# Kernel optimization log

Measured on AMD Instinct MI355X. Metric: run time of the kernel, lower is better.

The kernel has to match this reference:

```python
import math
import jax, jax.numpy as jnp
from jax import lax

D_MODEL = 1024
BATCH = 8
SEQ = 2048
DEPTH = 4
DEC_BATCH = 128
DEC_SEQ = 1
PAST_LEN = 16384

N_MIXERS = 3
LAYER_MIXER = tuple(i % N_MIXERS for i in range(DEPTH))
N_RET_LAYERS = LAYER_MIXER.count(0)
N_SSD_LAYERS = LAYER_MIXER.count(1)
N_HG_LAYERS = LAYER_MIXER.count(2)
EPS = 1e-6

RET_HEADS = D_MODEL // 256
RET_QK_DIM = D_MODEL // RET_HEADS
RET_V_DIM = 2 * RET_QK_DIM
RET_CHUNK = 128
ROPE_BASE = 10000.0

SSD_D_INNER = 2 * D_MODEL
SSD_HEAD_DIM = 64
SSD_HEADS = SSD_D_INNER // SSD_HEAD_DIM
SSD_GROUPS = 4
SSD_STATE = 128
SSD_CONV = 4
SSD_CONV_DIM = SSD_D_INNER + 2 * SSD_GROUPS * SSD_STATE
SSD_CHUNK = 128
DT_MIN = 0.001
DT_MAX = 0.1

HG_KEY_DIM = 128
HG_HEADS = D_MODEL // HG_KEY_DIM
HG_VAL_DIM = D_MODEL // HG_HEADS
HG_CHUNK = 64

D_FF = -(-8 * D_MODEL // (3 * 256)) * 256


def _rmsnorm(x, w=None):
    y = x * lax.rsqrt(jnp.mean(x * x, axis=-1, keepdims=True) + EPS)
    return y if w is None else y * w


def _rotary(x, pos):
    half = x.shape[-1] // 2
    inv = 1.0 / (ROPE_BASE ** (jnp.arange(half, dtype=jnp.float32) / half))
    ang = pos.astype(jnp.float32)[:, None] * inv[None, :]
    cos = jnp.cos(ang)[None, :, None, :]
    sin = jnp.sin(ang)[None, :, None, :]
    x1, x2 = x[..., :half], x[..., half:]
    return jnp.concatenate([x1 * cos - x2 * sin, x2 * cos + x1 * sin], axis=-1)


def _chunk_recurrence(q, k, v, log_a, h0, chunk):
    B, L = q.shape[0], q.shape[1]
    c = min(chunk, L)
    n = -(-L // c)
    pad = n * c - L

    def prep(t):
        t = t.astype(jnp.float32)
        if pad:
            t = jnp.pad(t, [(0, 0), (0, pad)] + [(0, 0)] * (t.ndim - 2))
        return jnp.moveaxis(t.reshape((B, n, c) + t.shape[2:]), 1, 0)

    qs, ks, vs, las = prep(q), prep(k), prep(v), prep(log_a)
    mask = jnp.tril(jnp.ones((c, c), dtype=bool))
    per_channel = log_a.ndim == 4

    def step(S, blk):
        qc, kc, vc, ac = blk
        cum = jnp.cumsum(ac, axis=1)
        tot = cum[:, -1]
        seg = cum[:, :, None] - cum[:, None]
        if per_channel:
            dec = jnp.exp(jnp.where(mask[None, :, :, None, None], seg, -jnp.inf))
            scores = jnp.einsum('bihk,bjhk,bijhk->bijh', qc, kc, dec)
            q_in = qc * jnp.exp(cum)
            k_out = kc * jnp.exp(tot[:, None] - cum)
            s_dec = jnp.exp(tot)[..., None]
        else:
            dec = jnp.exp(jnp.where(mask[None, :, :, None], seg, -jnp.inf))
            scores = jnp.einsum('bihk,bjhk->bijh', qc, kc) * dec
            q_in = qc * jnp.exp(cum)[..., None]
            k_out = kc * jnp.exp(tot[:, None] - cum)[..., None]
            s_dec = jnp.exp(tot)[..., None, None]
        o = jnp.einsum('bijh,bjhv->bihv', scores, vc) + jnp.einsum('bihk,bhkv->bihv', q_in, S)
        S = S * s_dec + jnp.einsum('bjhk,bjhv->bhkv', k_out, vc)
        return S, o

    S, o = lax.scan(step, h0.astype(jnp.float32), (qs, ks, vs, las))
    o = jnp.moveaxis(o, 0, 1).reshape((B, n * c) + o.shape[3:])[:, :L]
    return o, S


def _retention(h, pos, state, w_in, w_out):
    B, L, _ = h.shape
    qk = RET_HEADS * RET_QK_DIM
    vd = RET_HEADS * RET_V_DIM
    q, k, v, g = jnp.split(h @ w_in, [qk, 2 * qk, 2 * qk + vd], axis=-1)
    q = _rotary(q.reshape(B, L, RET_HEADS, RET_QK_DIM), pos)
    k = _rotary(k.reshape(B, L, RET_HEADS, RET_QK_DIM), pos) * (RET_QK_DIM ** -0.5)
    v = v.reshape(B, L, RET_HEADS, RET_V_DIM)
    log_gamma = jnp.log1p(-jnp.exp2(-5.0 - jnp.arange(RET_HEADS, dtype=jnp.float32)))
    log_a = jnp.broadcast_to(log_gamma, (B, L, RET_HEADS))
    o, new_state = _chunk_recurrence(q, k, v, log_a, state, RET_CHUNK)
    o = _rmsnorm(o).reshape(B, L, vd)
    return (jax.nn.silu(g) * o) @ w_out, new_state


def _ssd(h, state, conv_buf, w_in, conv_w, conv_b, dt_bias, a_log, d_skip, norm_w, w_out):
    B, L, _ = h.shape
    z, xbc, dt = jnp.split(h @ w_in, [SSD_D_INNER, SSD_D_INNER + SSD_CONV_DIM], axis=-1)
    xpad = jnp.concatenate([conv_buf.astype(jnp.float32), xbc], axis=1)
    conv = conv_b + sum(xpad[:, w:w + L] * conv_w[w] for w in range(SSD_CONV))
    new_buf = xpad[:, L:]
    xbc = jax.nn.silu(conv)
    gn = SSD_GROUPS * SSD_STATE
    xs, bm, cm = jnp.split(xbc, [SSD_D_INNER, SSD_D_INNER + gn], axis=-1)
    dt = jax.nn.softplus(dt + dt_bias)
    a = -jnp.exp(a_log.astype(jnp.float32))
    xs = xs.reshape(B, L, SSD_HEADS, SSD_HEAD_DIM)
    rep = SSD_HEADS // SSD_GROUPS
    bm = jnp.repeat(bm.reshape(B, L, SSD_GROUPS, SSD_STATE), rep, axis=2)
    cm = jnp.repeat(cm.reshape(B, L, SSD_GROUPS, SSD_STATE), rep, axis=2)
    y, new_state = _chunk_recurrence(cm, bm, xs * dt[..., None], dt * a, state, SSD_CHUNK)
    y = y + d_skip[:, None] * xs
    y = y.reshape(B, L, SSD_D_INNER) * jax.nn.silu(z)
    y = _rmsnorm(y.reshape(B, L, SSD_GROUPS, SSD_D_INNER // SSD_GROUPS)).reshape(B, L, SSD_D_INNER) * norm_w
    return y @ w_out, new_state, new_buf


def _hgrn2(h, state, lb, w_in, norm_w, w_out):
    B, L, _ = h.shape
    kd = HG_HEADS * HG_KEY_DIM
    vd = HG_HEADS * HG_VAL_DIM
    q, f, i, g = jnp.split(h @ w_in, [kd, 2 * kd, 2 * kd + vd], axis=-1)
    q = jax.nn.silu(q).reshape(B, L, HG_HEADS, HG_KEY_DIM) * (HG_KEY_DIM ** -0.5)
    f = lb + (1.0 - lb) * jax.nn.sigmoid(f)
    k = (1.0 - f).reshape(B, L, HG_HEADS, HG_KEY_DIM)
    log_a = jnp.log(f).reshape(B, L, HG_HEADS, HG_KEY_DIM)
    v = i.reshape(B, L, HG_HEADS, HG_VAL_DIM)
    o, new_state = _chunk_recurrence(q, k, v, log_a, state, HG_CHUNK)
    o = _rmsnorm(o, norm_w).reshape(B, L, vd) * jax.nn.silu(g)
    return o @ w_out, new_state


def _swiglu(h, w_in, w_out):
    gate, up = jnp.split(h @ w_in, 2, axis=-1)
    return (jax.nn.silu(gate) * up) @ w_out


def _trunk(x, c, pos0, h_ret, h_ssd, conv_buf, h_hg, p):
    B, L, _ = x.shape
    x = x.astype(jnp.float32)
    pos = pos0 + jnp.arange(L, dtype=jnp.int32)
    c_act = jax.nn.silu(c.astype(jnp.float32))
    lb = jnp.cumsum(jax.nn.softmax(p['hg_lb_logits'].astype(jnp.float32), axis=0), axis=0)
    lb = lb - lb[:1]
    new_ret, new_ssd, new_conv, new_hg = [], [], [], []
    for layer in range(DEPTH):
        mod = c_act @ p['w_ada'][layer] + p['b_ada'][layer]
        sh_m, sc_m, g_m, sh_f, sc_f, g_f = [m[:, None, :] for m in jnp.split(mod, 6, axis=-1)]
        h = _rmsnorm(x, p['norm_mix_pre'][layer]) * (1.0 + sc_m) + sh_m
        kind = LAYER_MIXER[layer]
        j = LAYER_MIXER[:layer].count(kind)
        if kind == 0:
            out, s = _retention(h, pos, h_ret[j], p['ret_w_in'][j], p['ret_w_out'][j])
            new_ret.append(s)
        elif kind == 1:
            out, s, buf = _ssd(h, h_ssd[j], conv_buf[j], p['ssd_w_in'][j], p['ssd_conv_w'][j],
                               p['ssd_conv_b'][j], p['ssd_dt_bias'][j], p['ssd_a_log'][j],
                               p['ssd_d'][j], p['ssd_norm'][j], p['ssd_w_out'][j])
            new_ssd.append(s)
            new_conv.append(buf)
        else:
            out, s = _hgrn2(h, h_hg[j], lb[layer], p['hg_w_in'][j], p['hg_norm'][j], p['hg_w_out'][j])
            new_hg.append(s)
        x = x + g_m * _rmsnorm(out, p['norm_mix_post'][layer])
        h = _rmsnorm(x, p['norm_ffn_pre'][layer]) * (1.0 + sc_f) + sh_f
        x = x + g_f * _rmsnorm(_swiglu(h, p['ffn_w_in'][layer], p['ffn_w_out'][layer]), p['norm_ffn_post'][layer])
    return x, jnp.stack(new_ret), jnp.stack(new_ssd), jnp.stack(new_conv), jnp.stack(new_hg)


def setup_inputs(seed: int = 0) -> dict:
    key = jax.random.key(seed)
    keys = iter(jax.random.split(key, 32))

    def nrm(shape, scale):
        return scale * jax.random.normal(next(keys), shape, jnp.float32)

    def gain(shape):
        return 1.0 + nrm(shape, 0.05)

    D = D_MODEL
    ret_in = 2 * RET_HEADS * RET_QK_DIM + 2 * RET_HEADS * RET_V_DIM
    ssd_in = 2 * SSD_D_INNER + 2 * SSD_GROUPS * SSD_STATE + SSD_HEADS
    hg_in = 2 * HG_HEADS * HG_KEY_DIM + 2 * HG_HEADS * HG_VAL_DIM
    dt = jnp.exp(jax.random.uniform(next(keys), (N_SSD_LAYERS, SSD_HEADS), jnp.float32,
                                    math.log(DT_MIN), math.log(DT_MAX)))
    a_log = jnp.log(jax.random.uniform(next(keys), (N_SSD_LAYERS, SSD_HEADS), jnp.float32, 1.0, 16.0))
    return {
        'x_prompt': nrm((BATCH, SEQ, D), 1.0),
        'x_sample': nrm((DEC_BATCH, DEC_SEQ, D), 1.0),
        'c_prompt': nrm((BATCH, D), 1.0),
        'c_sample': nrm((DEC_BATCH, D), 1.0),
        'state_ret': nrm((N_RET_LAYERS, DEC_BATCH, RET_HEADS, RET_QK_DIM, RET_V_DIM), 0.1),
        'state_ssd': nrm((N_SSD_LAYERS, DEC_BATCH, SSD_HEADS, SSD_STATE, SSD_HEAD_DIM), 0.1),
        'state_conv': nrm((N_SSD_LAYERS, DEC_BATCH, SSD_CONV - 1, SSD_CONV_DIM), 1.0),
        'state_hgrn': nrm((N_HG_LAYERS, DEC_BATCH, HG_HEADS, HG_KEY_DIM, HG_VAL_DIM), 0.3),
        'w_ada': nrm((DEPTH, D, 6 * D), 0.5 * D ** -0.5),
        'b_ada': nrm((DEPTH, 6 * D), 0.1),
        'norm_mix_pre': gain((DEPTH, D)),
        'norm_mix_post': gain((DEPTH, D)),
        'norm_ffn_pre': gain((DEPTH, D)),
        'norm_ffn_post': gain((DEPTH, D)),
        'ret_w_in': nrm((N_RET_LAYERS, D, ret_in), D ** -0.5),
        'ret_w_out': nrm((N_RET_LAYERS, RET_HEADS * RET_V_DIM, D), (RET_HEADS * RET_V_DIM) ** -0.5),
        'ssd_w_in': nrm((N_SSD_LAYERS, D, ssd_in), D ** -0.5),
        'ssd_conv_w': nrm((N_SSD_LAYERS, SSD_CONV, SSD_CONV_DIM), SSD_CONV ** -0.5),
        'ssd_conv_b': nrm((N_SSD_LAYERS, SSD_CONV_DIM), 0.02),
        'ssd_dt_bias': dt + jnp.log(-jnp.expm1(-dt)),
        'ssd_a_log': a_log,
        'ssd_d': gain((N_SSD_LAYERS, SSD_HEADS)),
        'ssd_norm': gain((N_SSD_LAYERS, SSD_D_INNER)),
        'ssd_w_out': nrm((N_SSD_LAYERS, SSD_D_INNER, D), SSD_D_INNER ** -0.5),
        'hg_w_in': nrm((N_HG_LAYERS, D, hg_in), D ** -0.5),
        'hg_lb_logits': nrm((DEPTH, HG_HEADS * HG_KEY_DIM), 1.0),
# ... rest of the reference not shown
```

## Files before the change

### kernel.hip

```cpp
#include <hip/hip_runtime.h>
#include <cstdio>
#include <cstdint>
namespace pg8 {
#define PG8_LAS __attribute__((address_space(3)))
typedef unsigned short bf16_t;
typedef short bf16x8 __attribute__((ext_vector_type(8)));
typedef float f32x4 __attribute__((ext_vector_type(4)));
typedef unsigned u32x4 __attribute__((ext_vector_type(4)));
constexpr int BM = 256, BK = 64, HALF = 128, HTB = HALF * BK * 2  , STAGE_BYTES = 8 * HTB, NXCD = 8, WGM = 8;

__host__ __device__ __forceinline__ int lds_byte(int r, int c) { const int st = (r >> 4) * 2 + (c >> 5), rr = r & 15, cc = c & 31, ob = rr * 64 + cc * 2; return st * 1024 + (ob ^ (((ob >> 9) & 1) << 5)); }
__host__ __device__ __forceinline__ void stage_rc(int b, int& R, int& C) { const int st = b / 1024, sb = b % 1024, swz = sb ^ (((sb >> 9) & 1) << 5); R = (st >> 1) * 16 + swz / 64; C = (st & 1) * 32 + (swz % 64) / 2; }
__host__ __device__ __forceinline__ int perm32(int rho) { const int n = rho >> 4, i = rho & 15; return 8 * (i >> 2) + 4 * n + (i & 3); }

struct Unit { int pm, pn; };
struct Gemm { const bf16_t* A; const bf16_t* Bt; int M, N, K; };

struct StaticOrder {
    int nM, nN, nwg, G, c;
    __host__ __device__ void init(int M, int N, int G_, int c_) { nM = M / BM; nN = N / BM; nwg = nM * nN; G = G_; c = c_; }
    __host__ __device__ bool next(int i, Unit& u) const {
        const long L = (long)i * G + c; if (L >= nwg) return false;
        int wgid = (int)L; { const int q = nwg / NXCD, r = nwg % NXCD, xcd = wgid % NXCD, off = wgid / NXCD; wgid = (xcd < r ? xcd * (q + 1) : r * (q + 1) + (xcd - r) * q) + off; }
        const int nig = WGM * nN, gid = wgid / nig, fm = gid * WGM, gsz = (nM - fm) < WGM ? (nM - fm) : WGM;
// ... 335 lines not shown
            bf16* dst = SG + (size_t)row * 2048 + (pn - 16) * 256 + ch; st8bf(dst, silu4(a0), silu4(a1)); st8bf(dst + 128, silu4(b0), silu4(b1));
        }
    }
};
struct EmitSsdIn {
    bf16 *SZ, *XBC;
    __device__ __forceinline__ void emit(int row, int ca, int cb, const f32x4 a0, const f32x4 a1, const f32x4 b0, const f32x4 b1) const {
        const int pn = ca >> 8, ch = ca & 255;
        if (pn < 8) { bf16* dst = SZ + (size_t)row * 2048 + pn * 256 + ch; st8bf(dst, silu4(a0), silu4(a1)); st8bf(dst + 128, silu4(b0), silu4(b1)); }
        else { bf16* dst = XBC + (size_t)row * 3072 + (pn - 8) * 256 + ch; st8bf(dst, a0, a1); st8bf(dst + 128, b0, b1); }
    }
};
struct EmitDt {
    float* DT;
    __device__ __forceinline__ void emit(int row, int ca, int cb, const f32x4 a0, const f32x4 a1, const f32x4 b0, const f32x4 b1) const {
        float* d = DT + (size_t)row * 32; *(GAS f32x4*)(d + (ca - SSD_INM)) = a0; *(GAS f32x4*)(d + (ca - SSD_INM) + 4) = a1; *(GAS f32x4*)(d + (cb - SSD_INM)) = b0; *(GAS f32x4*)(d + (cb - SSD_INM) + 4) = b1;
    }
};
struct EmitHgIn {
    bf16 *HQ, *HV, *HSG; float* LA; const float* lb;
    __device__ __forceinline__ f32x4 logf4(const f32x4 x, const float* l) const { f32x4 r;
#pragma unroll
        for (int e = 0; e < 4; ++e) { const float b = l[e]; r[e] = logf(b + (1.f - b) * sigmoidf_(x[e])); } return r; }
    __device__ __forceinline__ void emit(int row, int ca, int cb, const f32x4 a0, const f32x4 a1, const f32x4 b0, const f32x4 b1) const {
        const int pn = ca >> 8, ch = ca & 255;
        if (pn < 4) { bf16* dst = HQ + (size_t)row * 1024 + pn * 256 + ch; const float s = 0.08838834764831845f; st8bf(dst, silu4(a0) * s, silu4(a1) * s); st8bf(dst + 128, silu4(b0) * s, silu4(b1) * s); }
        else if (pn < 8) { const int col = (pn - 4) * 256 + ch; float* dst = LA + (size_t)row * 1024 + col;
            *(GAS f32x4*)dst = logf4(a0, lb + col); *(GAS f32x4*)(dst + 4) = logf4(a1, lb + col + 4); *(GAS f32x4*)(dst + 128) = logf4(b0, lb + col + 128); *(GAS f32x4*)(dst + 132) = logf4(b1, lb + col + 132); }
        else if (pn < 12) { bf16* dst = HV + (size_t)row * 1024 + (pn - 8) * 256 + ch; st8bf(dst, a0, a1); st8bf(dst + 128, b0, b1); }
        else { bf16* dst = HSG + (size_t)row * 1024 + (pn - 12) * 256 + ch; st8bf(dst, silu4(a0), silu4(a1)); st8bf(dst + 128, silu4(b0), silu4(b1)); }
    }
};
struct EmitOut {
    bf16* OUT;
    __device__ __forceinline__ void emit(int row, int ca, int cb, const f32x4 a0, const f32x4 a1, const f32x4 b0, const f32x4 b1) const {
        bf16* dst = OUT + (size_t)row * 1024; st8bf(dst + ca, a0, a1); st8bf(dst + cb, b0, b1);
    }
};
struct EmitFfnIn {
    bf16* ACT;
    __device__ __forceinline__ void emit(int row, int ca, int cb, const f32x4 a0, const f32x4 a1, const f32x4 b0, const f32x4 b1) const {
        bf16* dst = ACT + (size_t)row * DFF + (ca >> 8) * 128 + (ca & 255); st8bf(dst, silu4(a0) * b0, silu4(a1) * b1);
    }
};
struct EmitMod {
    float* MOD; const float* bias;
    __device__ __forceinline__ void emit(int row, int ca, int cb, const f32x4 a0, const f32x4 a1, const f32x4 b0, const f32x4 b1) const {
        float* d = MOD + (size_t)row * NMODALL;
        *(GAS f32x4*)(d + ca) = a0 + *(const GAS f32x4*)(bias + ca); *(GAS f32x4*)(d + ca + 4) = a1 + *(const GAS f32x4*)(bias + ca + 4);
        *(GAS f32x4*)(d + cb) = b0 + *(const GAS f32x4*)(bias + cb); *(GAS f32x4*)(d + cb + 4) = b1 + *(const GAS f32x4*)(bias + cb + 4);
    }
};

template <class Fn>
__device__ __forceinline__ void skinny_gemm(Frame& F, const bf16* A, int K, int nrg, int rowbase, const bf16* Bt, int ncu, bool dtmode, const Fn& f, int wg0) {
    const int w = F.wave, lane = F.lane, fr = lane & 15, fq = lane >> 4, KW = K >> 3;
    LAS float* red = (LAS float*)F.lds;
    const int nun = nrg * ncu;
    int first = (F.vcu - wg0) % F.G; if (first < 0) first += F.G;
    for (int u = first; u < nun; u += F.G) {
        const int rg = u / ncu, cu = u - rg * ncu;
        int ca, cb; if (dtmode) { ca = SSD_INM; cb = SSD_INM + 16; } else { ca = 256 * (cu >> 3) + 16 * (cu & 7); cb = ca + 128; }
        const bf16* ap = A + (size_t)(rg * 128 + fr) * K + w * KW + fq * 8;
        const bf16* bpa = Bt + (size_t)(ca + fr) * K + w * KW + fq * 8;
        const bf16* bpb = Bt + (size_t)(cb + fr) * K + w * KW + fq * 8;
        f32x4 acc[8][2];
#pragma unroll
        for (int mt = 0; mt < 8; ++mt) { acc[mt][0] = (f32x4){0.f, 0.f, 0.f, 0.f}; acc[mt][1] = (f32x4){0.f, 0.f, 0.f, 0.f}; }
        for (int k0 = 0; k0 < KW; k0 += 32) {
            const bf16x8 b0 = *(const GAS bf16x8*)(bpa + k0), b1 = *(const GAS bf16x8*)(bpb + k0);
            bf16x8 a[8];
#pragma unroll
            for (int mt = 0; mt < 8; ++mt) a[mt] = *(const GAS bf16x8*)(ap + (size_t)mt * 16 * K + k0);
#pragma unroll
            for (int mt = 0; mt < 8; ++mt) { acc[mt][0] = MFMA16(a[mt], b0, acc[mt][0]); acc[mt][1] = MFMA16(a[mt], b1, acc[mt][1]); }
        }
        __syncthreads();
#pragma unroll
        for (int mt = 0; mt < 8; ++mt)
#pragma unroll
            for (int nt = 0; nt < 2; ++nt)
#pragma unroll
                for (int r = 0; r < 4; ++r) red[(w * 128 + mt * 16 + fq * 4 + r) * 33 + nt * 16 + fr] = acc[mt][nt][r];
        __syncthreads();
        if (F.tid < 256) {
            const int row = F.tid >> 1, hf = F.tid & 1;
            float va[8], vb[8];
#pragma unroll
            for (int e = 0; e < 8; ++e) { va[e] = 0.f; vb[e] = 0.f; }
#pragma unroll
            for (int ww = 0; ww < 8; ++ww) { const LAS float* p = red + (ww * 128 + row) * 33 + hf * 8;
#pragma unroll
                for (int e = 0; e < 8; ++e) { va[e] += p[e]; vb[e] += p[16 + e]; } }
            f.emit(rowbase + rg * 128 + row, ca + hf * 8, cb + hf * 8, (f32x4){va[0], va[1], va[2], va[3]}, (f32x4){va[4], va[5], va[6], va[7]}, (f32x4){vb[0], vb[1], vb[2], vb[3]}, (f32x4){vb[4], vb[5], vb[6], vb[7]});
        }
    }
    __syncthreads();
}
static_assert(8 * 128 * 33 * 4 <= SCR_BYTES, "skinny reduction buffer");

__device__ __forceinline__ int cond_of_row(int row) { return row < MPR ? (row >> 11) : (BP + row - MPR); }
template <int MODE>
__device__ __forceinline__ void resnorm_phase(Frame& F, const float* xp, const float* xs, float* X, const bf16* Y, bf16* H, const float* MOD,
                                              const float* wpost, int goff, const float* wpre, int shoff, int scoff) {
    const int gw = F.vcu * NWAVES + F.wave, NGW = F.G * NWAVES, lane = F.lane;
    for (int row = gw; row < MT; row += NGW) {
        const float* modr = MOD + (size_t)cond_of_row(row) * NMODALL;
        f32x4 x[4];
        if (MODE == 0) {
            const float* src = row < MPR ? xp + (size_t)row * D : xs + (size_t)(row - MPR) * D;
#pragma unroll
            for (int j = 0; j < 4; ++j) x[j] = *(const GAS f32x4*)(src + 4 * lane + 256 * j);
        } else {
            f32x4 y[4]; float ss = 0.f;
#pragma unroll
            for (int j = 0; j < 4; ++j) { x[j] = *(const GAS f32x4*)(X + (size_t)row * D + 4 * lane + 256 * j);
                const v2u yw = *(const GAS v2u*)(Y + (size_t)row * D + 4 * lane + 256 * j);
                y[j] = (f32x4){bflo(yw.x), bfhi(yw.x), bflo(yw.y), bfhi(yw.y)};
                ss += (y[j][0] * y[j][0] + y[j][1] * y[j][1]) + (y[j][2] * y[j][2] + y[j][3] * y[j][3]); }
            const float r1 = rsqrtf(wave_sum(ss) * (1.f / D) + EPS);
#pragma unroll
            for (int j = 0; j < 4; ++j) { const f32x4 g = *(const GAS f32x4*)(modr + goff + 4 * lane + 256 * j), wp = *(const GAS f32x4*)(wpost + 4 * lane + 256 * j);
                x[j] = x[j] + g * (y[j] * r1) * wp; }
        }
#pragma unroll
        for (int j = 0; j < 4; ++j) *(GAS f32x4*)(X + (size_t)row * D + 4 * lane + 256 * j) = x[j];
        if (MODE != 2) {
            float s2 = 0.f;
#pragma unroll
            for (int j = 0; j < 4; ++j) s2 += (x[j][0] * x[j][0] + x[j][1] * x[j][1]) + (x[j][2] * x[j][2] + x[j][3] * x[j][3]);
            const float r2 = rsqrtf(wave_sum(s2) * (1.f / D) + EPS);
#pragma unroll
            for (int j = 0; j < 4; ++j) { const int c = 4 * lane + 256 * j;
                const f32x4 wp = *(const GAS f32x4*)(wpre + c), sc = *(const GAS f32x4*)(modr + scoff + c), sh = *(const GAS f32x4*)(modr + shoff + c);
                const f32x4 h = (x[j] * r2) * wp * (sc + 1.f) + sh;
                *(GAS v2u*)(H + (size_t)row * D + c) = pack4v(h); }
        }
    }
}
template <int MIX>
__device__ __forceinline__ void gatenorm_phase(Frame& F, const bf16* RO, const bf16* GATE, bf16* GO, const float* nw) {
    const int gw = F.vcu * NWAVES + F.wave, NGW = F.G * NWAVES, lane = F.lane;
    constexpr int W = (MIX == 2) ? 1024 : 2048, NJ = W / 512;
    for (int row = gw; row < MT; row += NGW) {
        float u[NJ][8], r[NJ];
#pragma unroll
        for (int j = 0; j < NJ; ++j) {
            const int c = 8 * lane + 512 * j;
            float o[8], g[8];
            unpack8(*(const GAS v4u*)(RO + (size_t)row * W + c), o); unpack8(*(const GAS v4u*)(GATE + (size_t)row * W + c), g);
            float ss = 0.f;
#pragma unroll
// ... 327 lines not shown
    }
    rec_store_state<CfHg>(F, S, st_out + ((size_t)(b * 8 + h) * 128) * 128 + vs * 32, 128);
}
__device__ __forceinline__ void hg_sample_items(Frame& F, const bf16* HQ, const float* LA, const bf16* HV, bf16* RO, const float* st_in, float* st_out) {
    const int gw = F.vcu * NWAVES + F.wave, NGW = F.G * NWAVES, lane = F.lane;
    LAS float* scr = (LAS float*)(F.lds + F.wave * 2048);
    __syncthreads();
    for (int item = gw; item < MS * 16; item += NGW) {
        const int bs = item >> 4, h = (item >> 1) & 7, vh = item & 1; const size_t rb = (size_t)(MPR + bs) * 1024 + h * 128;
        asm volatile("" ::: "memory");
#pragma unroll
        for (int r = 0; r < 2; ++r) { const int kk = lane + 64 * r; scr[kk] = __expf(LA[rb + kk]); scr[128 + kk] = bf2f(HQ[rb + kk]); }
        LDS_WAIT();
        const int v4 = (lane & 15) * 4, kq = lane >> 4;
        const v2u iw = *(const GAS v2u*)(HV + rb + vh * 64 + v4);
        const f32x4 iv = (f32x4){bflo(iw.x), bfhi(iw.x), bflo(iw.y), bfhi(iw.y)};
        const float* sin = st_in + ((size_t)(bs * 8 + h) * 128) * 128 + vh * 64 + v4; float* sout = st_out + ((size_t)(bs * 8 + h) * 128) * 128 + vh * 64 + v4;
        f32x4 o = (f32x4){0.f, 0.f, 0.f, 0.f};
#pragma unroll 8
        for (int i = 0; i < 32; ++i) { const int kk = 4 * i + kq; const float f = scr[kk];
            f32x4 s = __builtin_nontemporal_load((const GAS f32x4*)(sin + (size_t)kk * 128));
            s = s * f + iv * (1.f - f);
            __builtin_nontemporal_store(s, (GAS f32x4*)(sout + (size_t)kk * 128));
            o = o + s * scr[128 + kk]; }
#pragma unroll
        for (int e = 0; e < 4; ++e) { o[e] += __shfl_xor(o[e], 16); o[e] += __shfl_xor(o[e], 32); }
        if (lane < 16) *(GAS v2u*)(RO + rb + vh * 64 + v4) = pack4v(o);
        LDS_WAIT();
    }
    __syncthreads();
}

__device__ __forceinline__ void p0_transpose_item(const float* W, int K, int N, bf16* WT, LAS float* scr, int item, int lane, bool inter) {
    const int nblk = N / 32, kb = item / nblk, nb = item - kb * nblk, k0 = 64 * kb, n0 = 32 * nb;
    int s0 = n0; if (inter) { const int t = n0 >> 8, j = n0 & 255; s0 = j < 128 ? 128 * t + j : DFF + 128 * t + (j - 128); }
#pragma unroll 8
    for (int i = 0; i < 32; ++i) { const int kk = 2 * i + (lane >> 5); scr[kk * 33 + (lane & 31)] = W[(size_t)(k0 + kk) * N + s0 + (lane & 31)]; }
    LDS_WAIT(); asm volatile("" ::: "memory");
    const int c = lane & 7;
#pragma unroll
    for (int j = 0; j < 4; ++j) { const int n = (lane >> 3) + 8 * j; const LAS float* s = scr + (8 * c) * 33 + n;
        v4u o; o.x = cvt_pk_bf16(s[0 * 33], s[1 * 33]); o.y = cvt_pk_bf16(s[2 * 33], s[3 * 33]); o.z = cvt_pk_bf16(s[4 * 33], s[5 * 33]); o.w = cvt_pk_bf16(s[6 * 33], s[7 * 33]);
        *(GAS v4u*)(WT + (size_t)(n0 + n) * K + k0 + 8 * c) = o; }
    LDS_WAIT(); asm volatile("" ::: "memory");
}
__device__ __forceinline__ void p0_matrix(Frame& F, const float* W, int K, int N, bf16* WT, bool inter, int& itbase) {
    const int gw = F.vcu * NWAVES + F.wave, NGW = F.G * NWAVES, nit = (K / 64) * (N / 32);
    LAS float* scr = (LAS float*)(F.lds + F.wave * 16384);
    int first = (gw - itbase) % NGW; if (first < 0) first += NGW;
    for (int it = first; it < nit; it += NGW) p0_transpose_item(W, K, N, WT, scr, it, F.lane, inter);
    itbase += nit;
}

struct Args { const float* in[30]; float* out; unsigned char* ws; int ph_lo, ph_hi; };
enum { I_XP = 0, I_XS, I_CP, I_CS, I_SRET, I_SSSD, I_SCONV, I_SHG, I_WADA, I_BADA, I_NMPRE, I_NMPOST, I_NFPRE, I_NFPOST, I_RETIN, I_RETOUT, I_SSDIN, I_CONVW, I_CONVB, I_DTB, I_ALOG, I_SSDD,
       I_SSDNORM, I_SSDOUT, I_HGIN, I_HGLB, I_HGNORM, I_HGOUT, I_FFNIN, I_FFNOUT };
constexpr int N_PHASES = 3 + 8 * 4;

__global__ void __launch_bounds__(NWAVES * 64, 2) mk_fwd(Args args) {
    extern __shared__ __attribute__((aligned(16))) unsigned char lds_raw[];
    Frame F;
    F.lds = (LAS unsigned char*)lds_raw;
    F.tid = threadIdx.x; F.lane = F.tid & 63; F.wave = __builtin_amdgcn_readfirstlane(F.tid >> 6);
    F.G = gridDim.x; { const int bx = blockIdx.x; F.vcu = (F.G % 8 == 0) ? (bx % 8) * (F.G / 8) + bx / 8 : bx; }
    unsigned char* ws = args.ws;
    gu32* ctl = (gu32*)(ws + WS_CTL);
    for (int u = F.tid; u < (LDS_BYTES - LDSCTL_OFF) / 4; u += NWAVES * 64) ((LAS unsigned*)(F.lds + LDSCTL_OFF))[u] = 0u;
    __syncthreads();
    XcdBarrier bar; bar.bar = (unsigned*)(ctl + CW_BAR); bar.x = 0; bar.st = nullptr;
    if (MK_N_LAUNCHES == 1) bar = xcd_barrier_post((unsigned*)(ctl + CW_BAR), (volatile LAS unsigned*)(F.lds + LDSCTL_OFF) + 8);
    const int lo = args.ph_lo, hi = args.ph_hi;
#define IN(k) (lo <= (k) && (k) < hi)
#define SEAM(k) do { if (IN((k) + 1)) xcd_barrier(bar); } while (0)
#define INP(i) (args.in[i])
    float* const out = args.out;
    float* const X = out + O_Y;
    bf16* const Hb = (bf16*)(ws + WS_H); bf16* const RO = (bf16*)(ws + WS_RO); bf16* const GO = (bf16*)(ws + WS_GO); bf16* const OUTB = (bf16*)(ws + WS_OUT); bf16* const ACT = (bf16*)(ws + WS_ACT);
    float* const MOD = (float*)(ws + WS_MOD); float* const LB = (float*)(ws + WS_LB);
    bf16* const CACT = (bf16*)(ws + WS_CACT);
    bf16* const WADA = (bf16*)(ws + WS_WADA);
    unsigned char* const PJ = ws + WS_PROJ;

    if (IN(0)) {
        int itb = 0;
#pragma unroll 1
        for (int l = 0; l < 4; ++l) p0_matrix(F, INP(I_WADA) + (size_t)l * D * NMOD, D, NMOD, WADA + (size_t)l * NMOD * D, false, itb);
#pragma unroll 1
        for (int j = 0; j < 2; ++j) p0_matrix(F, INP(I_RETIN) + (size_t)j * D * RET_IN, D, RET_IN, (bf16*)(ws + WS_WRETIN) + (size_t)j * RET_IN * D, false, itb);
#pragma unroll 1
        for (int j = 0; j < 2; ++j) p0_matrix(F, INP(I_RETOUT) + (size_t)j * 2048 * D, 2048, D, (bf16*)(ws + WS_WRETOUT) + (size_t)j * D * 2048, false, itb);
        p0_matrix(F, INP(I_SSDIN), D, SSD_IN, (bf16*)(ws + WS_WSSDIN), false, itb);
        p0_matrix(F, INP(I_SSDOUT), 2048, D, (bf16*)(ws + WS_WSSDOUT), false, itb);
        p0_matrix(F, INP(I_HGIN), D, HG_IN, (bf16*)(ws + WS_WHGIN), false, itb);
        p0_matrix(F, INP(I_HGOUT), D, D, (bf16*)(ws + WS_WHGOUT), false, itb);
#pragma unroll 1
        for (int l = 0; l < 4; ++l) p0_matrix(F, INP(I_FFNIN) + (size_t)l * D * FFN_IN, D, FFN_IN, (bf16*)(ws + WS_WFFNIN) + (size_t)l * FFN_IN * D, true, itb);
#pragma unroll 1
        for (int l = 0; l < 4; ++l) p0_matrix(F, INP(I_FFNOUT) + (size_t)l * DFF * D, DFF, D, (bf16*)(ws + WS_WFFNOUT) + (size_t)l * D * DFF, false, itb);
        for (int idx = F.vcu * 512 + F.tid; idx < 256 * 128; idx += F.G * 512) { const int row = idx >> 7, c8 = (idx & 127) * 8; v4u o = (v4u){0u, 0u, 0u, 0u};
            if (row < NCOND) { const float* src = row < BP ? INP(I_CP) + (size_t)row * D : INP(I_CS) + (size_t)(row - BP) * D;
                const f32x4 a = *(const GAS f32x4*)(src + c8), b = *(const GAS f32x4*)(src + c8 + 4); o = pack8v(silu4(a), silu4(b)); }
            *(GAS v4u*)(CACT + (size_t)row * D + c8) = o; }
        for (int idx = F.vcu * 512 + F.tid; idx < 1024; idx += F.G * 512) { const float* lg = INP(I_HGLB);
            const float l0 = lg[idx], l1 = lg[1024 + idx], l2 = lg[2048 + idx], l3 = lg[3072 + idx], m = fmaxf(fmaxf(l0, l1), fmaxf(l2, l3));
            const float e0 = expf(l0 - m), e1 = expf(l1 - m), e2 = expf(l2 - m), e3 = expf(l3 - m); LB[idx] = (e1 + e2) / ((e0 + e1) + (e2 + e3)); }
        SEAM(0);
    }
    if (IN(1)) {
        const EmitMod E{MOD, INP(I_BADA)};
        skinny_gemm(F, CACT, D, 2, 0, WADA, (NMODALL / 256) * 8, false, E, 0);
        SEAM(1);
    }
    if (IN(2)) {
        resnorm_phase<0>(F, INP(I_XP), INP(I_XS), X, nullptr, Hb, MOD, nullptr, 0, INP(I_NMPRE), 0 * NMOD + 0 * D, 0 * NMOD + 1 * D);
        SEAM(2);
    }

#define MAIN_GEMM(EmitT, eobj, Aptr, Btptr, N_, K_) do { pg8::Gemm g_{(const pg8::bf16_t*)(Aptr), (const pg8::bf16_t*)(Btptr), MPR, (N_), (K_)}; pg8::StaticOrder S_; S_.init(MPR, (N_), F.G, (int)blockIdx.x); \
        const EpiGen<EmitT> E_{eobj}; pg8::gemm_phase<EpiGen<EmitT>, pg8::StaticOrder, PG8_ALIGN, PG8_SP2>(F.lds, g_, S_, E_); } while (0)
#define FFN_BLOCK(L, pb, LASTL) do { \
    if (IN((pb) + 4)) { resnorm_phase<1>(F, nullptr, nullptr, X, OUTB, Hb, MOD, INP(I_NMPOST) + (L) * D, (L) * NMOD + 2 * D, INP(I_NFPRE) + (L) * D, (L) * NMOD + 3 * D, (L) * NMOD + 4 * D); SEAM((pb) + 4); } \
    if (IN((pb) + 5)) { const bf16* wt_ = (const bf16*)(ws + WS_WFFNIN) + (size_t)(L) * FFN_IN * D; const EmitFfnIn e_{ACT}; \
        MAIN_GEMM(EmitFfnIn, e_, Hb, wt_, FFN_IN, D); skinny_gemm(F, Hb + (size_t)MPR * D, D, 1, MPR, wt_, (FFN_IN / 256) * 8, false, e_, 0); SEAM((pb) + 5); } \
    if (IN((pb) + 6)) { const bf16* wt_ = (const bf16*)(ws + WS_WFFNOUT) + (size_t)(L) * D * DFF; const EmitOut e_{OUTB}; \
        MAIN_GEMM(EmitOut, e_, ACT, wt_, D, DFF); skinny_gemm(F, ACT + (size_t)MPR * DFF, DFF, 1, MPR, wt_, (D / 256) * 8, false, e_, 0); SEAM((pb) + 6); } \
    if (IN((pb) + 7)) { if (LASTL) resnorm_phase<2>(F, nullptr, nullptr, X, OUTB, Hb, MOD, INP(I_NFPOST) + (L) * D, (L) * NMOD + 5 * D, nullptr, 0, 0); \
        else resnorm_phase<1>(F, nullptr, nullptr, X, OUTB, Hb, MOD, INP(I_NFPOST) + (L) * D, (L) * NMOD + 5 * D, INP(I_NMPRE) + ((L) + 1) * D, ((L) + 1) * NMOD + 0 * D, ((L) + 1) * NMOD + 1 * D); \
        if (!(LASTL)) SEAM((pb) + 7); } } while (0)
#define OUT_PROJ(pb, wt, K_) do { if (IN((pb) + 3)) { const EmitOut e_{OUTB}; MAIN_GEMM(EmitOut, e_, GO, (wt), D, (K_)); skinny_gemm(F, GO + (size_t)MPR * (K_), (K_), 1, MPR, (wt), (D / 256) * 8, false, e_, 0); SEAM((pb) + 3); } } while (0)
#define RET_LAYER(L, J, pb) do { \
    bf16* const Qp_ = (bf16*)(PJ + PJ_RET_Q); bf16* const Kp_ = (bf16*)(PJ + PJ_RET_K); bf16* const Vp_ = (bf16*)(PJ + PJ_RET_V); bf16* const SGp_ = (bf16*)(PJ + PJ_RET_SG); \
    if (IN((pb) + 0)) { const bf16* wt_ = (const bf16*)(ws + WS_WRETIN) + (size_t)(J) * RET_IN * D; const EmitRetIn e_{Qp_, Kp_, Vp_, SGp_}; \
        MAIN_GEMM(EmitRetIn, e_, Hb, wt_, RET_IN, D); skinny_gemm(F, Hb + (size_t)MPR * D, D, 1, MPR, wt_, (RET_IN / 256) * 8, false, e_, 0); SEAM((pb) + 0); } \
    if (IN((pb) + 1)) { for (int item = F.vcu; item < 256; item += F.G) ret_prompt_item(F, item, Qp_, Kp_, Vp_, RO, out + O_RETP + (size_t)(J) * 8 * 4 * 256 * 512); \
        ret_sample_items(F, Qp_, Kp_, Vp_, RO, INP(I_SRET) + (size_t)(J) * 128 * 4 * 256 * 512, out + O_RETS + (size_t)(J) * 128 * 4 * 256 * 512); SEAM((pb) + 1); } \
    if (IN((pb) + 2)) { gatenorm_phase<0>(F, RO, SGp_, GO, nullptr); SEAM((pb) + 2); } \
    OUT_PROJ(pb, (const bf16*)(ws + WS_WRETOUT) + (size_t)(J) * D * 2048, 2048); \
    } while (0)

    RET_LAYER(0, 0, 3);
    FFN_BLOCK(0, 3, false);
    {
        constexpr int pb = 11;
        bf16* const SZ_ = (bf16*)(PJ + PJ_SSD_SZ); bf16* const XBC_ = (bf16*)(PJ + PJ_SSD_XBC); float* const DT_ = (float*)(PJ + PJ_SSD_DT);
        if (IN(pb + 0)) { const bf16* wt_ = (const bf16*)(ws + WS_WSSDIN); const EmitSsdIn e_{SZ_, XBC_}; const EmitDt ed_{DT_};
            MAIN_GEMM(EmitSsdIn, e_, Hb, wt_, SSD_INM, D);
            skinny_gemm(F, Hb + (size_t)MPR * D, D, 1, MPR, wt_, (SSD_INM / 256) * 8, false, e_, 0);
            skinny_gemm(F, Hb, D, MT / 128, 0, wt_, 1, true, ed_, 160);
            SEAM(pb + 0); }
        if (IN(pb + 1)) {
            for (int item = F.vcu; item < 256; item += F.G) ssd_prompt_item(F, item, XBC_, DT_, RO, out + O_SSDP, INP(I_CONVW), INP(I_CONVB), INP(I_DTB), INP(I_ALOG), INP(I_SSDD));
            ssd_sample_items(F, XBC_, DT_, RO, INP(I_SSSD), out + O_SSDS, INP(I_SCONV), INP(I_CONVW), INP(I_CONVB), INP(I_DTB), INP(I_ALOG), INP(I_SSDD));
            ssd_conv_out(F, XBC_, INP(I_SCONV), out + O_CONVP, out + O_CONVS);
            SEAM(pb + 1); }
        if (IN(pb + 2)) { gatenorm_phase<1>(F, RO, SZ_, GO, INP(I_SSDNORM)); SEAM(pb + 2); }
        OUT_PROJ(pb, (const bf16*)(ws + WS_WSSDOUT), 2048);
    }
    FFN_BLOCK(1, 11, false);
    {
        constexpr int pb = 19;
        bf16* const HQ_ = (bf16*)(PJ + PJ_HG_Q); float* const LA_ = (float*)(PJ + PJ_HG_LA); bf16* const HV_ = (bf16*)(PJ + PJ_HG_V); bf16* const HSG_ = (bf16*)(PJ + PJ_HG_SG);
        if (IN(pb + 0)) { const bf16* wt_ = (const bf16*)(ws + WS_WHGIN); const EmitHgIn e_{HQ_, HV_, HSG_, LA_, LB};
            MAIN_GEMM(EmitHgIn, e_, Hb, wt_, HG_IN, D); skinny_gemm(F, Hb + (size_t)MPR * D, D, 1, MPR, wt_, (HG_IN / 256) * 8, false, e_, 0); SEAM(pb + 0); }
        if (IN(pb + 1)) {
            for (int item = F.vcu; item < 256; item += F.G) hg_prompt_item(F, item, HQ_, LA_, HV_, RO, out + O_HGP);
            hg_sample_items(F, HQ_, LA_, HV_, RO, INP(I_SHG), out + O_HGS);
            SEAM(pb + 1); }
        if (IN(pb + 2)) { gatenorm_phase<2>(F, RO, HSG_, GO, INP(I_HGNORM)); SEAM(pb + 2); }
        OUT_PROJ(pb, (const bf16*)(ws + WS_WHGOUT), 1024);
    }
    FFN_BLOCK(2, 19, false);
    RET_LAYER(3, 1, 27);
    FFN_BLOCK(3, 27, true);
#undef IN
#undef SEAM
}

extern "C" void kernel_launch(void* const* d_in, const int* in_sizes, int n_in, void* d_out, int out_size, void* d_ws, size_t ws_size, hipStream_t stream) {
    static int grid = 0;
    if (grid == 0) {
        if (n_in != 30 || (size_t)out_size != O_END || ws_size < WS_END) { fprintf(stderr, "kernel_launch: unexpected shapes (n_in %d out %d ws %zu)\n", n_in, out_size, ws_size); grid = -1; return; }
        int dev = 0, cus = 0, per_cu = 0;
        if (hipGetDevice(&dev) != hipSuccess || hipDeviceGetAttribute(&cus, hipDeviceAttributeMultiprocessorCount, dev) != hipSuccess) { grid = -1; return; }
        if (hipFuncSetAttribute((const void*)mk_fwd, hipFuncAttributeMaxDynamicSharedMemorySize, LDS_BYTES) != hipSuccess) { fprintf(stderr, "kernel_launch: hipFuncSetAttribute failed\n"); grid = -1; return; }
        if (hipOccupancyMaxActiveBlocksPerMultiprocessor(&per_cu, (const void*)mk_fwd, NWAVES * 64, LDS_BYTES) != hipSuccess || per_cu < 1) { fprintf(stderr, "kernel_launch: occupancy query says %d\n", per_cu); }
        (void)hipGetLastError();
        grid = cus;
    }
    if (grid < 0) return;
    if (hipMemsetAsync((char*)d_ws + WS_CTL, 0, CTL_ZERO_BYTES, stream) != hipSuccess) { fprintf(stderr, "kernel_launch: memset failed\n"); return; }
    Args a{};
    for (int i = 0; i < 30; ++i) a.in[i] = (const float*)d_in[i];
    a.out = (float*)d_out; a.ws = (unsigned char*)d_ws;
#if MK_N_LAUNCHES == 1
    a.ph_lo = 0; a.ph_hi = N_PHASES;
    hipLaunchKernelGGL(mk_fwd, dim3(grid), dim3(NWAVES * 64), LDS_BYTES, stream, a);
#else
    for (int p = 0; p < N_PHASES; ++p) { a.ph_lo = p; a.ph_hi = p + 1; hipLaunchKernelGGL(mk_fwd, dim3(grid), dim3(NWAVES * 64), LDS_BYTES, stream, a); }
#endif
    const hipError_t le = hipPeekAtLastError();
    if (le != hipSuccess) fprintf(stderr, "kernel_launch: launch failed: %s\n", hipGetErrorName(le));
}
```

Baseline: 4.058 ms.

## Retile skinny decode GEMMs with row-count masking, prefetch, and swizzled reduction

New measurement: 3.967 ms. 2.2% less time.

```diff
diff --git a/kernel.hip b/kernel.hip
--- a/kernel.hip
+++ b/kernel.hip
@@ -411,52 +411,59 @@
     }
 };
 
-template <class Fn>
-__device__ __forceinline__ void skinny_gemm(Frame& F, const bf16* A, int K, int nrg, int rowbase, const bf16* Bt, int ncu, bool dtmode, const Fn& f, int wg0) {
-    const int w = F.wave, lane = F.lane, fr = lane & 15, fq = lane >> 4, KW = K >> 3;
-    LAS float* red = (LAS float*)F.lds;
-    const int nun = nrg * ncu;
-    int first = (F.vcu - wg0) % F.G; if (first < 0) first += F.G;
-    for (int u = first; u < nun; u += F.G) {
+template <int NMT, class Fn>
+__device__ __forceinline__ void skinny_gemm(Frame& F, const bf16* A, int K, int nrg, int nrows, int rowbase, const bf16* Bt, int ncu, bool dtmode, const Fn& f, int wg0, int span) {
+    const int w = F.wave, lane = F.lane, fr = lane & 15, fq = lane >> 4, KW = K >> 3, nsteps = KW >> 5;
+    constexpr int R = NMT * 16;
+    LAS unsigned char* red = F.lds;
+    const int nun = nrg * ncu, me = (int)blockIdx.x - wg0;
+    if (me >= 0 && me < span) {
+    for (int u = me; u < nun; u += span) {
         const int rg = u / ncu, cu = u - rg * ncu;
         int ca, cb; if (dtmode) { ca = SSD_INM; cb = SSD_INM + 16; } else { ca = 256 * (cu >> 3) + 16 * (cu & 7); cb = ca + 128; }
-        const bf16* ap = A + (size_t)(rg * 128 + fr) * K + w * KW + fq * 8;
+        int nact = (nrows - rg * R + 15) >> 4; nact = nact > NMT ? NMT : nact;
+        const bf16* ap = A + (size_t)(rg * R + fr) * K + w * KW + fq * 8;
         const bf16* bpa = Bt + (size_t)(ca + fr) * K + w * KW + fq * 8;
         const bf16* bpb = Bt + (size_t)(cb + fr) * K + w * KW + fq * 8;
-        f32x4 acc[8][2];
-#pragma unroll
-        for (int mt = 0; mt < 8; ++mt) { acc[mt][0] = (f32x4){0.f, 0.f, 0.f, 0.f}; acc[mt][1] = (f32x4){0.f, 0.f, 0.f, 0.f}; }
-        for (int k0 = 0; k0 < KW; k0 += 32) {
-            const bf16x8 b0 = *(const GAS bf16x8*)(bpa + k0), b1 = *(const GAS bf16x8*)(bpb + k0);
-            bf16x8 a[8];
-#pragma unroll
-            for (int mt = 0; mt < 8; ++mt) a[mt] = *(const GAS bf16x8*)(ap + (size_t)mt * 16 * K + k0);
-#pragma unroll
-            for (int mt = 0; mt < 8; ++mt) { acc[mt][0] = MFMA16(a[mt], b0, acc[mt][0]); acc[mt][1] = MFMA16(a[mt], b1, acc[mt][1]); }
+        f32x4 acc[NMT][2];
+#pragma unroll
+        for (int mt = 0; mt < NMT; ++mt) { acc[mt][0] = (f32x4){0.f, 0.f, 0.f, 0.f}; acc[mt][1] = (f32x4){0.f, 0.f, 0.f, 0.f}; }
+        bf16x8 ca_[NMT], cb0, cb1, na_[NMT], nb0, nb1;
+        cb0 = *(const GAS bf16x8*)(bpa); cb1 = *(const GAS bf16x8*)(bpb);
+#pragma unroll
+        for (int mt = 0; mt < NMT; ++mt) { ca_[mt] = (bf16x8){0, 0, 0, 0, 0, 0, 0, 0}; if (mt < nact) ca_[mt] = *(const GAS bf16x8*)(ap + (size_t)mt * 16 * K); }
+#pragma unroll 2
+        for (int s = 0; s < nsteps; ++s) {
+            const int k1 = (s + 1 < nsteps ? s + 1 : s) * 32;
+            nb0 = *(const GAS bf16x8*)(bpa + k1); nb1 = *(const GAS bf16x8*)(bpb + k1);
+#pragma unroll
+            for (int mt = 0; mt < NMT; ++mt) { na_[mt] = ca_[mt]; if (mt < nact) na_[mt] = *(const GAS bf16x8*)(ap + (size_t)mt * 16 * K + k1); }
+#pragma unroll
+            for (int mt = 0; mt < NMT; ++mt) if (mt < nact) { acc[mt][0] = MFMA16(cb0, ca_[mt], acc[mt][0]); acc[mt][1] = MFMA16(cb1, ca_[mt], acc[mt][1]); }
+            cb0 = nb0; cb1 = nb1;
+#pragma unroll
+            for (int mt = 0; mt < NMT; ++mt) ca_[mt] = na_[mt];
         }
         __syncthreads();
 #pragma unroll
-        for (int mt = 0; mt < 8; ++mt)
-#pragma unroll
-            for (int nt = 0; nt < 2; ++nt)
-#pragma unroll
-                for (int r = 0; r < 4; ++r) red[(w * 128 + mt * 16 + fq * 4 + r) * 33 + nt * 16 + fr] = acc[mt][nt][r];
+        for (int mt = 0; mt < NMT; ++mt)
+#pragma unroll
+            for (int nt = 0; nt < 2; ++nt) { const int row = mt * 16 + fr; *(LAS f32x4*)(red + ((w * R + row) * 8 + ((4 * nt + fq) ^ (row & 7))) * 16) = acc[mt][nt]; }
         __syncthreads();
-        if (F.tid < 256) {
+        if (F.tid < 2 * R) {
             const int row = F.tid >> 1, hf = F.tid & 1;
-            float va[8], vb[8];
-#pragma unroll
-            for (int e = 0; e < 8; ++e) { va[e] = 0.f; vb[e] = 0.f; }
-#pragma unroll
-            for (int ww = 0; ww < 8; ++ww) { const LAS float* p = red + (ww * 128 + row) * 33 + hf * 8;
-#pragma unroll
-                for (int e = 0; e < 8; ++e) { va[e] += p[e]; vb[e] += p[16 + e]; } }
-            f.emit(rowbase + rg * 128 + row, ca + hf * 8, cb + hf * 8, (f32x4){va[0], va[1], va[2], va[3]}, (f32x4){va[4], va[5], va[6], va[7]}, (f32x4){vb[0], vb[1], vb[2], vb[3]}, (f32x4){vb[4], vb[5], vb[6], vb[7]});
+            f32x4 va0 = (f32x4){0.f, 0.f, 0.f, 0.f}, va1 = va0, vb0 = va0, vb1 = va0;
+#pragma unroll
+            for (int ww = 0; ww < 8; ++ww) { const LAS unsigned char* pr = red + (ww * R + row) * 128;
+                va0 += *(const LAS f32x4*)(pr + ((2 * hf) ^ (row & 7)) * 16); va1 += *(const LAS f32x4*)(pr + ((2 * hf + 1) ^ (row & 7)) * 16);
+                vb0 += *(const LAS f32x4*)(pr + ((4 + 2 * hf) ^ (row & 7)) * 16); vb1 += *(const LAS f32x4*)(pr + ((5 + 2 * hf) ^ (row & 7)) * 16); }
+            if (rg * R + row < nrows) f.emit(rowbase + rg * R + row, ca + hf * 8, cb + hf * 8, va0, va1, vb0, vb1);
         }
     }
-    __syncthreads();
-}
-static_assert(8 * 128 * 33 * 4 <= SCR_BYTES, "skinny reduction buffer");
+    }
+    __syncthreads();
+}
+static_assert(8 * 128 * 128 <= SCR_BYTES, "skinny reduction buffer");
 
 __device__ __forceinline__ int cond_of_row(int row) { return row < MPR ? (row >> 11) : (BP + row - MPR); }
 template <int MODE>
@@ -890,6 +897,25 @@
     itbase += nit;
 }
 
+#ifndef REP_PROMPT
+#define REP_PROMPT 1
+#endif
+#ifndef REP_SAMPLE
+#define REP_SAMPLE 1
+#endif
+#ifndef REP_GEMM
+#define REP_GEMM 1
+#endif
+#ifndef REP_GN
+#define REP_GN 1
+#endif
+#ifndef REP_P0
+#define REP_P0 1
+#endif
+#ifndef REP_SKINNY
+#define REP_SKINNY 1
+#endif
+#define REPEAT(n) _Pragma("unroll 1") for (int rep_ = 0; rep_ < (n); ++rep_)
 struct Args { const float* in[30]; float* out; unsigned char* ws; int ph_lo, ph_hi; };
 enum { I_XP = 0, I_XS, I_CP, I_CS, I_SRET, I_SSSD, I_SCONV, I_SHG, I_WADA, I_BADA, I_NMPRE, I_NMPOST, I_NFPRE, I_NFPOST, I_RETIN, I_RETOUT, I_SSDIN, I_CONVW, I_CONVB, I_DTB, I_ALOG, I_SSDD,
        I_SSDNORM, I_SSDOUT, I_HGIN, I_HGLB, I_HGNORM, I_HGOUT, I_FFNIN, I_FFNOUT };
@@ -919,7 +945,7 @@
     bf16* const WADA = (bf16*)(ws + WS_WADA);
     unsigned char* const PJ = ws + WS_PROJ;
 
-    if (IN(0)) {
+    if (IN(0)) { REPEAT(REP_P0) {
         int itb = 0;
 #pragma unroll 1
         for (int l = 0; l < 4; ++l) p0_matrix(F, INP(I_WADA) + (size_t)l * D * NMOD, D, NMOD, WADA + (size_t)l * NMOD * D, false, itb);
@@ -942,11 +968,12 @@
         for (int idx = F.vcu * 512 + F.tid; idx < 1024; idx += F.G * 512) { const float* lg = INP(I_HGLB);
             const float l0 = lg[idx], l1 = lg[1024 + idx], l2 = lg[2048 + idx], l3 = lg[3072 + idx], m = fmaxf(fmaxf(l0, l1), fmaxf(l2, l3));
             const float e0 = expf(l0 - m), e1 = expf(l1 - m), e2 = expf(l2 - m), e3 = expf(l3 - m); LB[idx] = (e1 + e2) / ((e0 + e1) + (e2 + e3)); }
+        }
         SEAM(0);
     }
     if (IN(1)) {
         const EmitMod E{MOD, INP(I_BADA)};
-        skinny_gemm(F, CACT, D, 2, 0, WADA, (NMODALL / 256) * 8, false, E, 0);
+        REPEAT(REP_SKINNY) skinny_gemm<8>(F, CACT, D, 2, NCOND, 0, WADA, (NMODALL / 256) * 8, false, E, 0, F.G);
         SEAM(1);
     }
     if (IN(2)) {
@@ -955,24 +982,24 @@
     }
 
 #define MAIN_GEMM(EmitT, eobj, Aptr, Btptr, N_, K_) do { pg8::Gemm g_{(const pg8::bf16_t*)(Aptr), (const pg8::bf16_t*)(Btptr), MPR, (N_), (K_)}; pg8::StaticOrder S_; S_.init(MPR, (N_), F.G, (int)blockIdx.x); \
-        const EpiGen<EmitT> E_{eobj}; pg8::gemm_phase<EpiGen<EmitT>, pg8::StaticOrder, PG8_ALIGN, PG8_SP2>(F.lds, g_, S_, E_); } while (0)
+        const EpiGen<EmitT> E_{eobj}; _Pragma("unroll") for (int rg_ = 0; rg_ < REP_GEMM; ++rg_) pg8::gemm_phase<EpiGen<EmitT>, pg8::StaticOrder, PG8_ALIGN, PG8_SP2>(F.lds, g_, S_, E_); } while (0)
 #define FFN_BLOCK(L, pb, LASTL) do { \
     if (IN((pb) + 4)) { resnorm_phase<1>(F, nullptr, nullptr, X, OUTB, Hb, MOD, INP(I_NMPOST) + (L) * D, (L) * NMOD + 2 * D, INP(I_NFPRE) + (L) * D, (L) * NMOD + 3 * D, (L) * NMOD + 4 * D); SEAM((pb) + 4); } \
     if (IN((pb) + 5)) { const bf16* wt_ = (const bf16*)(ws + WS_WFFNIN) + (size_t)(L) * FFN_IN * D; const EmitFfnIn e_{ACT}; \
-        MAIN_GEMM(EmitFfnIn, e_, Hb, wt_, FFN_IN, D); skinny_gemm(F, Hb + (size_t)MPR * D, D, 1, MPR, wt_, (FFN_IN / 256) * 8, false, e_, 0); SEAM((pb) + 5); } \
+        MAIN_GEMM(EmitFfnIn, e_, Hb, wt_, FFN_IN, D); REPEAT(REP_SKINNY) skinny_gemm<8>(F, Hb + (size_t)MPR * D, D, 1, MS, MPR, wt_, (FFN_IN / 256) * 8, false, e_, F.G / 2, F.G / 2); SEAM((pb) + 5); } \
     if (IN((pb) + 6)) { const bf16* wt_ = (const bf16*)(ws + WS_WFFNOUT) + (size_t)(L) * D * DFF; const EmitOut e_{OUTB}; \
-        MAIN_GEMM(EmitOut, e_, ACT, wt_, D, DFF); skinny_gemm(F, ACT + (size_t)MPR * DFF, DFF, 1, MPR, wt_, (D / 256) * 8, false, e_, 0); SEAM((pb) + 6); } \
+        MAIN_GEMM(EmitOut, e_, ACT, wt_, D, DFF); REPEAT(REP_SKINNY) skinny_gemm<4>(F, ACT + (size_t)MPR * DFF, DFF, 2, MS, MPR, wt_, (D / 256) * 8, false, e_, 0, F.G); SEAM((pb) + 6); } \
     if (IN((pb) + 7)) { if (LASTL) resnorm_phase<2>(F, nullptr, nullptr, X, OUTB, Hb, MOD, INP(I_NFPOST) + (L) * D, (L) * NMOD + 5 * D, nullptr, 0, 0); \
         else resnorm_phase<1>(F, nullptr, nullptr, X, OUTB, Hb, MOD, INP(I_NFPOST) + (L) * D, (L) * NMOD + 5 * D, INP(I_NMPRE) + ((L) + 1) * D, ((L) + 1) * NMOD + 0 * D, ((L) + 1) * NMOD + 1 * D); \
         if (!(LASTL)) SEAM((pb) + 7); } } while (0)
-#define OUT_PROJ(pb, wt, K_) do { if (IN((pb) + 3)) { const EmitOut e_{OUTB}; MAIN_GEMM(EmitOut, e_, GO, (wt), D, (K_)); skinny_gemm(F, GO + (size_t)MPR * (K_), (K_), 1, MPR, (wt), (D / 256) * 8, false, e_, 0); SEAM((pb) + 3); } } while (0)
+#define OUT_PROJ(pb, wt, K_) do { if (IN((pb) + 3)) { const EmitOut e_{OUTB}; MAIN_GEMM(EmitOut, e_, GO, (wt), D, (K_)); REPEAT(REP_SKINNY) skinny_gemm<4>(F, GO + (size_t)MPR * (K_), (K_), 2, MS, MPR, (wt), (D / 256) * 8, false, e_, 0, F.G); SEAM((pb) + 3); } } while (0)
 #define RET_LAYER(L, J, pb) do { \
     bf16* const Qp_ = (bf16*)(PJ + PJ_RET_Q); bf16* const Kp_ = (bf16*)(PJ + PJ_RET_K); bf16* const Vp_ = (bf16*)(PJ + PJ_RET_V); bf16* const SGp_ = (bf16*)(PJ + PJ_RET_SG); \
     if (IN((pb) + 0)) { const bf16* wt_ = (const bf16*)(ws + WS_WRETIN) + (size_t)(J) * RET_IN * D; const EmitRetIn e_{Qp_, Kp_, Vp_, SGp_}; \
-        MAIN_GEMM(EmitRetIn, e_, Hb, wt_, RET_IN, D); skinny_gemm(F, Hb + (size_t)MPR * D, D, 1, MPR, wt_, (RET_IN / 256) * 8, false, e_, 0); SEAM((pb) + 0); } \
-    if (IN((pb) + 1)) { for (int item = F.vcu; item < 256; item += F.G) ret_prompt_item(F, item, Qp_, Kp_, Vp_, RO, out + O_RETP + (size_t)(J) * 8 * 4 * 256 * 512); \
-        ret_sample_items(F, Qp_, Kp_, Vp_, RO, INP(I_SRET) + (size_t)(J) * 128 * 4 * 256 * 512, out + O_RETS + (size_t)(J) * 128 * 4 * 256 * 512); SEAM((pb) + 1); } \
-    if (IN((pb) + 2)) { gatenorm_phase<0>(F, RO, SGp_, GO, nullptr); SEAM((pb) + 2); } \
+        MAIN_GEMM(EmitRetIn, e_, Hb, wt_, RET_IN, D); REPEAT(REP_SKINNY) skinny_gemm<8>(F, Hb + (size_t)MPR * D, D, 1, MS, MPR, wt_, (RET_IN / 256) * 8, false, e_, 0, F.G); SEAM((pb) + 0); } \
+    if (IN((pb) + 1)) { REPEAT(REP_PROMPT) for (int item = F.vcu; item < 256; item += F.G) ret_prompt_item(F, item, Qp_, Kp_, Vp_, RO, out + O_RETP + (size_t)(J) * 8 * 4 * 256 * 512); \
+        REPEAT(REP_SAMPLE) ret_sample_items(F, Qp_, Kp_, Vp_, RO, INP(I_SRET) + (size_t)(J) * 128 * 4 * 256 * 512, out + O_RETS + (size_t)(J) * 128 * 4 * 256 * 512); SEAM((pb) + 1); } \
+    if (IN((pb) + 2)) { REPEAT(REP_GN) gatenorm_phase<0>(F, RO, SGp_, GO, nullptr); SEAM((pb) + 2); } \
     OUT_PROJ(pb, (const bf16*)(ws + WS_WRETOUT) + (size_t)(J) * D * 2048, 2048); \
     } while (0)
 
@@ -983,15 +1010,15 @@
         bf16* const SZ_ = (bf16*)(PJ + PJ_SSD_SZ); bf16* const XBC_ = (bf16*)(PJ + PJ_SSD_XBC); float* const DT_ = (float*)(PJ + PJ_SSD_DT);
         if (IN(pb + 0)) { const bf16* wt_ = (const bf16*)(ws + WS_WSSDIN); const EmitSsdIn e_{SZ_, XBC_}; const EmitDt ed_{DT_};
             MAIN_GEMM(EmitSsdIn, e_, Hb, wt_, SSD_INM, D);
-            skinny_gemm(F, Hb + (size_t)MPR * D, D, 1, MPR, wt_, (SSD_INM / 256) * 8, false, e_, 0);
-            skinny_gemm(F, Hb, D, MT / 128, 0, wt_, 1, true, ed_, 160);
+            REPEAT(REP_SKINNY) skinny_gemm<8>(F, Hb + (size_t)MPR * D, D, 1, MS, MPR, wt_, (SSD_INM / 256) * 8, false, e_, 0, F.G);
+            REPEAT(REP_SKINNY) skinny_gemm<8>(F, Hb, D, MT / 128, MT, 0, wt_, 1, true, ed_, 100, 129);
             SEAM(pb + 0); }
         if (IN(pb + 1)) {
-            for (int item = F.vcu; item < 256; item += F.G) ssd_prompt_item(F, item, XBC_, DT_, RO, out + O_SSDP, INP(I_CONVW), INP(I_CONVB), INP(I_DTB), INP(I_ALOG), INP(I_SSDD));
-            ssd_sample_items(F, XBC_, DT_, RO, INP(I_SSSD), out + O_SSDS, INP(I_SCONV), INP(I_CONVW), INP(I_CONVB), INP(I_DTB), INP(I_ALOG), INP(I_SSDD));
+            REPEAT(REP_PROMPT) for (int item = F.vcu; item < 256; item += F.G) ssd_prompt_item(F, item, XBC_, DT_, RO, out + O_SSDP, INP(I_CONVW), INP(I_CONVB), INP(I_DTB), INP(I_ALOG), INP(I_SSDD));
+            REPEAT(REP_SAMPLE) ssd_sample_items(F, XBC_, DT_, RO, INP(I_SSSD), out + O_SSDS, INP(I_SCONV), INP(I_CONVW), INP(I_CONVB), INP(I_DTB), INP(I_ALOG), INP(I_SSDD));
             ssd_conv_out(F, XBC_, INP(I_SCONV), out + O_CONVP, out + O_CONVS);
             SEAM(pb + 1); }
-        if (IN(pb + 2)) { gatenorm_phase<1>(F, RO, SZ_, GO, INP(I_SSDNORM)); SEAM(pb + 2); }
+        if (IN(pb + 2)) { REPEAT(REP_GN) gatenorm_phase<1>(F, RO, SZ_, GO, INP(I_SSDNORM)); SEAM(pb + 2); }
         OUT_PROJ(pb, (const bf16*)(ws + WS_WSSDOUT), 2048);
     }
     FFN_BLOCK(1, 11, false);
@@ -999,12 +1026,12 @@
         constexpr int pb = 19;
         bf16* const HQ_ = (bf16*)(PJ + PJ_HG_Q); float* const LA_ = (float*)(PJ + PJ_HG_LA); bf16* const HV_ = (bf16*)(PJ + PJ_HG_V); bf16* const HSG_ = (bf16*)(PJ + PJ_HG_SG);
         if (IN(pb + 0)) { const bf16* wt_ = (const bf16*)(ws + WS_WHGIN); const EmitHgIn e_{HQ_, HV_, HSG_, LA_, LB};
-            MAIN_GEMM(EmitHgIn, e_, Hb, wt_, HG_IN, D); skinny_gemm(F, Hb + (size_t)MPR * D, D, 1, MPR, wt_, (HG_IN / 256) * 8, false, e_, 0); SEAM(pb + 0); }
+            MAIN_GEMM(EmitHgIn, e_, Hb, wt_, HG_IN, D); REPEAT(REP_SKINNY) skinny_gemm<8>(F, Hb + (size_t)MPR * D, D, 1, MS, MPR, wt_, (HG_IN / 256) * 8, false, e_, 0, F.G); SEAM(pb + 0); }
         if (IN(pb + 1)) {
-            for (int item = F.vcu; item < 256; item += F.G) hg_prompt_item(F, item, HQ_, LA_, HV_, RO, out + O_HGP);
-            hg_sample_items(F, HQ_, LA_, HV_, RO, INP(I_SHG), out + O_HGS);
+            REPEAT(REP_PROMPT) for (int item = F.vcu; item < 256; item += F.G) hg_prompt_item(F, item, HQ_, LA_, HV_, RO, out + O_HGP);
+            REPEAT(REP_SAMPLE) hg_sample_items(F, HQ_, LA_, HV_, RO, INP(I_SHG), out + O_HGS);
             SEAM(pb + 1); }
-        if (IN(pb + 2)) { gatenorm_phase<2>(F, RO, HSG_, GO, INP(I_HGNORM)); SEAM(pb + 2); }
+        if (IN(pb + 2)) { REPEAT(REP_GN) gatenorm_phase<2>(F, RO, HSG_, GO, INP(I_HGNORM)); SEAM(pb + 2); }
         OUT_PROJ(pb, (const bf16*)(ws + WS_WHGOUT), 1024);
     }
     FFN_BLOCK(2, 19, false);
```
